# Performance work log

Hardware: AMD Instinct MI355X
Metric: run time of the kernel (lower is better)

Reference implementation:

```python
import jax, jax.numpy as jnp
from jax import lax
import numpy as np

D_MODEL = 2048
BATCH = 4
SEQ = 4096
DEPTH = 4

GRID_W = 64
CTX_LEN = 256
EPS = 1e-6
N_MOD = 6

MLA_HEADS = 8
MLA_NOPE = 128
MLA_ROPE = 64
MLA_V = 128
MLA_QK = MLA_NOPE + MLA_ROPE
Q_LORA = 512
KV_LORA = 256
MLA_WIDTH = MLA_HEADS * MLA_V
ATTN_BLOCK = 128
ROPE_THETA = 10000.0
ROPE_HALF = MLA_ROPE // 2
ROPE_AXIS = MLA_ROPE // 2

GLA_HEADS = 4
GLA_HEAD_K = 128
GLA_HEAD_V = 256
GLA_KEY = GLA_HEADS * GLA_HEAD_K
GLA_WIDTH = GLA_HEADS * GLA_HEAD_V
GK_RANK = 16
GK_NORMALIZER = 16.0
GLA_CHUNK = 64

MIX_WIDTH = MLA_WIDTH + GLA_WIDTH
IN_SPLITS = (Q_LORA, KV_LORA, MLA_ROPE, GLA_KEY, GLA_KEY, GLA_WIDTH, GLA_WIDTH, GK_RANK, GK_RANK)
IN_COLS = sum(IN_SPLITS)

PEER_HEADS = 8
PEER_DKEY = 256
N_KEYS = 128
N_EXPERTS = N_KEYS * N_KEYS
PEER_TOPK = 16
PEER_BLOCK = 128


def rmsnorm(x, g):
    xf = x.astype(jnp.float32)
    y = xf * lax.rsqrt(jnp.mean(xf * xf, axis=-1, keepdims=True) + EPS)
    return (y * g.astype(jnp.float32)).astype(x.dtype)


def modulate(x, g, shift, scale):
    return rmsnorm(x, g) * (1 + scale) + shift


def axial_rope_tables(t, dtype):
    rows = t // GRID_W
    row = jnp.repeat(jnp.arange(rows, dtype=jnp.float32), GRID_W)
    col = jnp.tile(jnp.arange(GRID_W, dtype=jnp.float32), rows)
    inv_freq = 1.0 / (ROPE_THETA ** (jnp.arange(0, ROPE_AXIS, 2, dtype=jnp.float32) / ROPE_AXIS))
    ang = jnp.concatenate([row[:, None] * inv_freq, col[:, None] * inv_freq], axis=-1)
    return jnp.cos(ang).astype(dtype), jnp.sin(ang).astype(dtype)


def apply_rope(x, cos, sin):
    x1, x2 = x[..., :ROPE_HALF], x[..., ROPE_HALF:]
    cos = cos[None, :, None, :]
    sin = sin[None, :, None, :]
    return jnp.concatenate([x1 * cos - x2 * sin, x1 * sin + x2 * cos], axis=-1)


def mixer_projections(h, w_in, q_norm_g, kv_norm_g, w_uq, w_ukv, w_gk2, b_gk, rope):
    b, t, _ = h.shape
    splits = [int(i) for i in np.cumsum(IN_SPLITS[:-1])]
    c_q, c_kv, k_r, gq, gk, gv, gg, lr_f, lr_b = jnp.split(h @ w_in, splits, axis=-1)
    q = (rmsnorm(c_q, q_norm_g) @ w_uq).reshape(b, t, MLA_HEADS, MLA_QK)
    kv = (rmsnorm(c_kv, kv_norm_g) @ w_ukv).reshape(b, t, MLA_HEADS, MLA_NOPE + MLA_V)
    q_nope, q_rope = q[..., :MLA_NOPE], q[..., MLA_NOPE:]
    k_nope, v = kv[..., :MLA_NOPE], kv[..., MLA_NOPE:]
    k_rope = k_r[:, :, None, :]
    if rope is not None:
        cos, sin = rope
        q_rope = apply_rope(q_rope, cos, sin)
        k_rope = apply_rope(k_rope, cos, sin)
    q = jnp.concatenate([q_nope, q_rope], axis=-1)
    k = jnp.concatenate([k_nope, jnp.broadcast_to(k_rope, (b, t, MLA_HEADS, MLA_ROPE))], axis=-1)

    def heads(z, d):
        return z.reshape(b, t, GLA_HEADS, d).transpose(0, 2, 1, 3)

    def log_decay(lr, i):
        z = (lr @ w_gk2[i] + b_gk[i]).astype(jnp.float32)
        return heads(jax.nn.log_sigmoid(z) / GK_NORMALIZER, GLA_HEAD_K)

    gla = (heads(gq, GLA_HEAD_K) * (GLA_HEAD_K ** -0.5), heads(gk, GLA_HEAD_K), heads(gv, GLA_HEAD_V),
           log_decay(lr_f, 0), log_decay(lr_b, 1), gg)
    return (q, k, v), gla


def attend(q, k, v):
    s = jnp.einsum('bqhd,bkhd->bhqk', q, k).astype(jnp.float32) * (MLA_QK ** -0.5)
    p = jax.nn.softmax(s, axis=-1).astype(v.dtype)
    return jnp.einsum('bhqk,bkhd->bqhd', p, v)


def latent_attention(q, k_all, v_all):
    b, t, h, d = q.shape
    nb = t // ATTN_BLOCK
    qb = q.reshape(b, nb, ATTN_BLOCK, h, d).transpose(1, 0, 2, 3, 4)
    ob = lax.map(lambda blk: attend(blk, k_all, v_all), qb)
    return ob.transpose(1, 0, 2, 3, 4).reshape(b, t, h * MLA_V)


def gla_chunked(q, k, v, loga, s0):
    b, h, t, dk = q.shape
    dv = v.shape[-1]
    n = t // GLA_CHUNK
    f32 = jnp.float32
    qc = q.reshape(b, h, n, GLA_CHUNK, dk).astype(f32)
    kc = k.reshape(b, h, n, GLA_CHUNK, dk).astype(f32)
    vc = v.reshape(b, h, n, GLA_CHUNK, dv).astype(f32)
    cum = jnp.cumsum(loga.reshape(b, h, n, GLA_CHUNK, dk).astype(f32), axis=3)
    last = cum[..., -1:, :]
    q_dec = qc * jnp.exp(cum)
    k_dec = kc * jnp.exp(-cum)
    k_end = kc * jnp.exp(last - cum)
    mask = jnp.tril(jnp.ones((GLA_CHUNK, GLA_CHUNK), dtype=bool))
    a = jnp.where(mask, jnp.einsum('bhncd,bhnjd->bhncj', q_dec, k_dec), 0.0)
    o_intra = jnp.einsum('bhncj,bhnje->bhnce', a, vc)
    ds = jnp.einsum('bhncd,bhnce->bhnde', k_end, vc)
    decay = jnp.exp(last[..., 0, :])

    def step(s, inp):
        dec_n, ds_n = inp
        return dec_n[..., None] * s + ds_n, s

    s_final, s_enter = lax.scan(step, s0.astype(f32), (jnp.moveaxis(decay, 2, 0), jnp.moveaxis(ds, 2, 0)))
    s_enter = jnp.moveaxis(s_enter, 0, 2)
    o = o_intra + jnp.einsum('bhncd,bhnde->bhnce', q_dec, s_enter)
    return o.reshape(b, h, t, dv), s_final


def gla_bidirectional(q, k, v, loga_f, loga_b, s0_f, s0_b):
    o_f, s_f = gla_chunked(q, k, v, loga_f, s0_f)
    flip = lambda z: jnp.flip(z, axis=2)
    o_b, s_b = gla_chunked(flip(q), flip(k), flip(v), flip(loga_b), s0_b)
    return o_f + flip(o_b), s_f, s_b


def gla_output(o, gg, norm_g):
    b, h, t, dv = o.shape
    o = rmsnorm(o.transpose(0, 2, 1, 3), norm_g).reshape(b, t, GLA_WIDTH)
    return (o * jax.nn.silu(gg)).astype(gg.dtype)


def token_mixer(h_lat, h_ctx, rope, w_in, q_norm_g, kv_norm_g, w_uq, w_ukv, w_gk2, b_gk,
                gla_norm_g, w_out, ctx_out):
    b, t, _ = h_lat.shape
    (q_l, k_l, v_l), gla_l = mixer_projections(h_lat, w_in, q_norm_g, kv_norm_g, w_uq, w_ukv, w_gk2, b_gk, rope)
    (q_c, k_c, v_c), gla_c = mixer_projections(h_ctx, w_in, q_norm_g, kv_norm_g, w_uq, w_ukv, w_gk2, b_gk, None)
    k_all = jnp.concatenate([k_c, k_l], axis=1)
    v_all = jnp.concatenate([v_c, v_l], axis=1)
    mla_l = latent_attention(q_l, k_all, v_all)
    zeros = jnp.zeros((b, GLA_HEADS, GLA_HEAD_K, GLA_HEAD_V), jnp.float32)
    o_c, s_f, s_b = gla_bidirectional(*gla_c[:5], zeros, zeros)
    o_l, _, _ = gla_bidirectional(*gla_l[:5], s_f, s_b)
    y_lat = jnp.concatenate([mla_l, gla_output(o_l, gla_l[5], gla_norm_g)], axis=-1) @ w_out
    if not ctx_out:
        return y_lat, None
    mla_c = attend(q_c, k_c, v_c).reshape(b, h_ctx.shape[1], MLA_WIDTH)
    y_ctx = jnp.concatenate([mla_c, gla_output(o_c, gla_c[5], gla_norm_g)], axis=-1) @ w_out
    return y_lat, y_ctx


def peer_block(h, w_query, sub_keys, expert_u, expert_v):
    m = h.shape[0]
    q = (h @ w_query).reshape(m, PEER_HEADS, 2, PEER_DKEY // 2)
    s1 = jnp.einsum('mhd,hkd->mhk', q[:, :, 0], sub_keys[0]).astype(jnp.float32)
    s2 = jnp.einsum('mhd,hkd->mhk', q[:, :, 1], sub_keys[1]).astype(jnp.float32)
    s1t, i1 = lax.top_k(s1, PEER_TOPK)
    s2t, i2 = lax.top_k(s2, PEER_TOPK)
    cand = (s1t[..., :, None] + s2t[..., None, :]).reshape(m, PEER_HEADS, PEER_TOPK * PEER_TOPK)
    cand_idx = (i1[..., :, None] * N_KEYS + i2[..., None, :]).reshape(m, PEER_HEADS, PEER_TOPK * PEER_TOPK)
    top_s, pos = lax.top_k(cand, PEER_TOPK)
    idx = jnp.take_along_axis(cand_idx, pos, axis=-1)
    gate = jax.nn.softmax(top_s, axis=-1).astype(h.dtype)
    act = jax.nn.gelu(jnp.einsum('mhkd,md->mhk', expert_u[idx], h)) * gate
    return jnp.einsum('mhk,mhkd->md', act, expert_v[idx])


def peer(h, w_query, sub_keys, expert_u, expert_v):
    b, t, d = h.shape
    hb = h.reshape(-1, PEER_BLOCK, d)
    out = lax.map(lambda blk: peer_block(blk, w_query, sub_keys, expert_u, expert_v), hb)
    return out.reshape(b, t, d)


def setup_inputs(seed: int = 0) -> dict:
    key = jax.random.key(seed)
    ks = jax.random.split(key, 22)
    f32 = jnp.float32
    nrm = lambda k, shape, s: jax.random.normal(k, shape, f32) * s
    gain = lambda k, shape: 1.0 + 0.02 * jax.random.normal(k, shape, f32)
    L, D = DEPTH, D_MODEL
    return {
        'x': nrm(ks[0], (BATCH, SEQ, D), 1.0),
        'c': nrm(ks[1], (BATCH, D), 1.0),
        'ctx': nrm(ks[2], (BATCH, CTX_LEN, D), 1.0),
        'c_ctx': nrm(ks[3], (D,), 1.0),
        'w_ada': nrm(ks[4], (L, D, N_MOD * D), 0.5 * D ** -0.5),
        'b_ada': nrm(ks[5], (L, N_MOD * D), 0.02),
        'norm_mix_g': gain(ks[6], (L, D)),
        'norm_ffn_g': gain(ks[7], (L, D)),
        'w_in': nrm(ks[8], (L, D, IN_COLS), D ** -0.5),
        'q_norm_g': gain(ks[9], (L, Q_LORA)),
        'kv_norm_g': gain(ks[10], (L, KV_LORA)),
        'w_uq': nrm(ks[11], (L, Q_LORA, MLA_HEADS * MLA_QK), Q_LORA ** -0.5),
        'w_ukv': nrm(ks[12], (L, KV_LORA, MLA_HEADS * (MLA_NOPE + MLA_V)), KV_LORA ** -0.5),
        'w_gk2': nrm(ks[13], (L, 2, GK_RANK, GLA_KEY), GK_RANK ** -0.5),
        'b_gk': nrm(ks[14], (L, 2, GLA_KEY), 0.1),
        'gla_norm_g': gain(ks[15], (L, GLA_HEAD_V)),
        'w_out': nrm(ks[16], (L, MIX_WIDTH, D), MIX_WIDTH ** -0.5),
        'w_query': nrm(ks[17], (L, D, PEER_HEADS * PEER_DKEY), D ** -0.5),
        'sub_keys': nrm(ks[18], (L, 2, PEER_HEADS, N_KEYS, PEER_DKEY // 2), (PEER_DKEY // 2) ** -0.5),
        'expert_u': nrm(ks[19], (L, N_EXPERTS, D), D ** -0.5),
        'expert_v': nrm(ks[20], (L, N_EXPERTS, D), D ** -0.5),
# ... rest of the reference not shown
```

## Files before the change

kernel.hip:

```cpp
#include <hip/hip_runtime.h>
#include <cstdio>
#include <cstdint>

#ifndef MK_MULTI
#define MK_MULTI 0
#endif

#define GAS __attribute__((address_space(1)))
#define LAS __attribute__((address_space(3)))
typedef unsigned short bf16_t;
typedef short bf16x8 __attribute__((ext_vector_type(8)));
typedef short s16x4 __attribute__((ext_vector_type(4)));
typedef float f32x2 __attribute__((ext_vector_type(2)));
typedef float f32x4 __attribute__((ext_vector_type(4)));
typedef float f32x16 __attribute__((ext_vector_type(16)));
typedef unsigned u32x2 __attribute__((ext_vector_type(2)));
typedef unsigned u32x4 __attribute__((ext_vector_type(4)));
typedef __bf16 bf16v2 __attribute__((ext_vector_type(2)));
typedef unsigned u32x6 __attribute__((ext_vector_type(6)));
typedef float f32x32 __attribute__((ext_vector_type(32)));
typedef __bf16 bf16x32v __attribute__((ext_vector_type(32)));
typedef unsigned u32x16 __attribute__((ext_vector_type(16)));

constexpr int DM = 2048, NB = 4, SEQ = 4096, CTX = 256, RPB = SEQ + CTX, NTOK = NB * RPB, DEPTH = 4;
// ... 27 lines not shown
constexpr size_t WS_H = WS_XRES + (size_t)NTOK * DM * 4;
constexpr size_t WS_P = WS_H + (size_t)NTOK * DM * 2;
constexpr size_t WS_SIDE = WS_P + (size_t)NTOK * PW * 2;
constexpr size_t WS_Q = WS_SIDE + (size_t)NTOK * SIDEW * 4;
constexpr size_t WS_KV = WS_Q + (size_t)NTOK * 1536 * 2;
constexpr size_t WS_KR = WS_KV + (size_t)NTOK * 2048 * 2;
constexpr size_t WS_MIX = WS_KR + (size_t)NTOK * 64 * 2;
constexpr size_t WS_QDEC = WS_MIX + (size_t)NTOK * DM * 2;
constexpr size_t WS_OINTRA = WS_QDEC + (size_t)NGU * 2 * 64 * 128 * 2;
constexpr size_t WS_DS = WS_OINTRA + (size_t)NTOK * 1024 * 4;
constexpr size_t WS_DEC = WS_DS + (size_t)2 * 16 * NCH * 32768 * 2;
constexpr size_t WS_SENT = WS_DEC + al256((size_t)2 * 16 * NCH * 128 * 4);
constexpr size_t WS_QP = WS_SENT + (size_t)2 * 16 * NCH * 32768 * 2;
constexpr size_t WS_IDX = WS_QP + (size_t)NTOK * DM * 2;
constexpr size_t WS_GATE = WS_IDX + (size_t)NTOK * 128 * 4;
constexpr size_t WS_END = WS_GATE + (size_t)NTOK * 128 * 4;

constexpr int CW_DBG = 8;
constexpr int CW_BAR = 4096;
constexpr int CW_RND = 8192;

constexpr int LDS_BYTES = 163840;
constexpr int LDS_CTL_OFF = LDS_BYTES - 256;

__device__ __forceinline__ unsigned cvt_pk(float lo, float hi) { unsigned r; asm volatile("v_cvt_pk_bf16_f32 %0, %1, %2" : "=v"(r) : "v"(lo), "v"(hi)); return r; }
__device__ __forceinline__ unsigned cvt_pk_safe(float lo, float hi) { const f32x2 v = {lo, hi}; const bf16v2 b = __builtin_convertvector(v, bf16v2); return __builtin_bit_cast(unsigned, b); }
__device__ __forceinline__ unsigned cvt_pk_asm(float lo, float hi) { unsigned r; asm volatile("v_cvt_pk_bf16_f32 %0, %1, %2" : "=v"(r) : "v"(lo), "v"(hi)); return r; }
__device__ __forceinline__ float bflo(unsigned w) { return __builtin_bit_cast(float, w << 16); }
__device__ __forceinline__ float bfhi(unsigned w) { return __builtin_bit_cast(float, w & 0xffff0000u); }
__device__ __forceinline__ float bf2f(bf16_t b) { return __builtin_bit_cast(float, (unsigned)b << 16); }
__device__ __forceinline__ bf16_t f2bf_safe(float f) { return (bf16_t)(cvt_pk_safe(f, 0.f) & 0xffffu); }
__device__ __forceinline__ bf16_t f2bf(float f) { return (bf16_t)(cvt_pk(f, 0.f) & 0xffffu); }
#define DPP_I(v, ctrl) __builtin_amdgcn_update_dpp(0, (v), (ctrl), 0xF, 0xF, true)
__device__ __forceinline__ int shx_i(int v, int o) {
    switch (o) {
    case 1: return DPP_I(v, 0xB1);
    case 2: return DPP_I(v, 0x4E);
    case 4: return DPP_I(DPP_I(v, 0x1B), 0x141);
    case 8: return DPP_I(v, 0x128);
    default: return __shfl_xor(v, o);
    }
}
__device__ __forceinline__ float shx_f(float v, int o) { return __builtin_bit_cast(float, shx_i(__builtin_bit_cast(int, v), o)); }
#define DPP_F(v, ctrl) __builtin_bit_cast(float, DPP_I(__builtin_bit_cast(int, (v)), (ctrl)))
#define RL_F(v, l) __builtin_bit_cast(float, __builtin_amdgcn_readlane(__builtin_bit_cast(int, (v)), (l)))
__device__ __forceinline__ float wave_sum(float v) {
    v += DPP_F(v, 0xB1); v += DPP_F(v, 0x4E); v += DPP_F(v, 0x141); v += DPP_F(v, 0x140);
    return (RL_F(v, 0) + RL_F(v, 16)) + (RL_F(v, 32) + RL_F(v, 48));
}
__device__ __forceinline__ float wave_max(float v) {
    v = fmaxf(v, DPP_F(v, 0xB1)); v = fmaxf(v, DPP_F(v, 0x4E)); v = fmaxf(v, DPP_F(v, 0x141)); v = fmaxf(v, DPP_F(v, 0x140));
    return fmaxf(fmaxf(RL_F(v, 0), RL_F(v, 16)), fmaxf(RL_F(v, 32), RL_F(v, 48)));
}
__device__ __forceinline__ int wave_sum_i(int v) {
    v += DPP_I(v, 0xB1); v += DPP_I(v, 0x4E); v += DPP_I(v, 0x141); v += DPP_I(v, 0x140);
    return (__builtin_amdgcn_readlane(v, 0) + __builtin_amdgcn_readlane(v, 16)) + (__builtin_amdgcn_readlane(v, 32) + __builtin_amdgcn_readlane(v, 48));
}
__device__ __forceinline__ int crow(int r, int hi) { return (r & 3) + 8 * (r >> 2) + 4 * hi; }
__device__ __forceinline__ int modrow(int r) { const int b = r / RPB; return (r - b * RPB) < CTX ? 4 : b; }
__device__ __forceinline__ int lane_id() { int l; asm volatile("v_mbcnt_lo_u32_b32 %0, -1, 0\n\tv_mbcnt_hi_u32_b32 %0, -1, %0" : "=&v"(l)); return l; }
#define LDS_WAIT() asm volatile("s_waitcnt lgkmcnt(0)" ::: "memory")
#define VM_WAIT() asm volatile("s_waitcnt vmcnt(0)" ::: "memory")
#define SBAR() __builtin_amdgcn_sched_barrier(0)
#define LAUNDER_G(p) do { GAS unsigned char* _g = (GAS unsigned char*)(p); asm volatile("" : "+s"(_g)); (p) = (unsigned char*)_g; } while (0)

namespace pg8 {
#define PG8_LAS __attribute__((address_space(3)))
typedef unsigned short bf16_t;
typedef short bf16x8 __attribute__((ext_vector_type(8)));
typedef float f32x4 __attribute__((ext_vector_type(4)));
typedef unsigned u32x4 __attribute__((ext_vector_type(4)));
constexpr int BM = 256, BK = 64, HALF = 128, HTB = HALF * BK * 2  , STAGE_BYTES = 8 * HTB, NXCD = 8, WGM = 8;

// ... 379 lines not shown
            if (r < I_IN) {
                bf16_t* mainp = (bf16_t*)(ws + WS_WIN) + (size_t)l * PW * DM; bf16_t* sidep = (bf16_t*)(ws + WS_WSIDE) + (size_t)l * SIDEW * DM;
                transpose_item(A.in(8) + (size_t)l * DM * 3936, DM, 3936, r, scr, lane, [=](int n) -> bf16_t* {
                    return n < 768 ? mainp + (size_t)n * DM : n < 832 ? sidep + (size_t)(n - 768) * DM : n < 3904 ? mainp + (size_t)(n - 64) * DM : sidep + (size_t)(64 + n - 3904) * DM; });
                continue; }
            r -= I_IN;
            if (r < I_UQ) {
                bf16_t* dst = (bf16_t*)(ws + WS_WUQ) + (size_t)l * 1536 * 512;
                transpose_item(A.in(11) + (size_t)l * 512 * 1536, 512, 1536, r, scr, lane, [=](int n) -> bf16_t* {
                    const int hh = n / 192, j = n - hh * 192; const int jn = j < 128 ? j : (j < 160 ? 128 + 2 * (j - 128) : 128 + 2 * (j - 160) + 1); return dst + (size_t)(hh * 192 + jn) * 512; });
                continue; }
            r -= I_UQ;
            if (r < I_UKV) { bf16_t* dst = (bf16_t*)(ws + WS_WUKV) + (size_t)l * 2048 * 256;
                transpose_item(A.in(12) + (size_t)l * 256 * 2048, 256, 2048, r, scr, lane, [=](int n) -> bf16_t* { return dst + (size_t)n * 256; }); continue; }
            r -= I_UKV;
            if (r < I_SQ) { bf16_t* dst = (bf16_t*)(ws + WS_WOUT) + (size_t)l * DM * DM;
                transpose_item(A.in(16) + (size_t)l * DM * DM, DM, DM, r, scr, lane, [=](int n) -> bf16_t* { return dst + (size_t)n * DM; }); continue; }
            r -= I_SQ;
            { bf16_t* dst = (bf16_t*)(ws + WS_WQRY) + (size_t)l * DM * DM;
                transpose_item(A.in(17) + (size_t)l * DM * DM, DM, DM, r, scr, lane, [=](int n) -> bf16_t* { return dst + (size_t)n * DM; }); }
        }
    }
    {
        const size_t gt = (size_t)bid * NTHR + tid, NT = (size_t)G * NTHR;
        {
            const int gw = bid * NWAVES + wave, NGW = G * NWAVES;
            for (int rr = gw; rr < 2 * DEPTH * NEXP; rr += NGW) { const bool isu = rr < DEPTH * NEXP; const int row = isu ? rr : rr - DEPTH * NEXP;
                const float* src = (isu ? A.in(19) : A.in(20)) + (size_t)row * DM;
                f32x4 x[8]; float ss = 0.f;
#pragma unroll
                for (int i = 0; i < 8; ++i) { x[i] = *(const f32x4*)(src + (lane + 64 * i) * 4); ss += (x[i].x * x[i].x + x[i].y * x[i].y) + (x[i].z * x[i].z + x[i].w * x[i].w); }
                ss = wave_sum(ss); const float rms = sqrtf(ss * (1.0f / DM));
                u32x4 p; float sc;
                if (isu) { sc = rms > 0.f ? rms * (1.0f / 3.0f) : 1.0f; const float inv = 1.0f / sc;
#pragma unroll
                    for (int w = 0; w < 4; ++w) { const f32x4 a = x[2 * w], c = x[2 * w + 1]; const float av[4] = {a.x, a.y, a.z, a.w}, cv[4] = {c.x, c.y, c.z, c.w}; unsigned d = 0u;
#pragma unroll
                        for (int b = 0; b < 4; ++b) { const int n0 = (int)fminf(fmaxf(floorf(av[b] * inv + 8.0f), 0.f), 15.f), n1 = (int)fminf(fmaxf(floorf(cv[b] * inv + 8.0f), 0.f), 15.f);
                            d |= ((unsigned)n0 << (8 * b)) | ((unsigned)n1 << (8 * b + 4)); }
                        p[w] = d; }
                } else { sc = rms > 0.f ? rms * 0.5f : 1.0f; const float inv = 1.0f / sc;
#pragma unroll
                    for (int w = 0; w < 4; ++w) { const f32x4 a = x[2 * w], c = x[2 * w + 1]; unsigned d = 0u;
#define Q4C(v) fminf(fmaxf((v) * inv, -6.0f), 6.0f)
                        d = __builtin_amdgcn_cvt_scalef32_pk_fp4_f32(d, Q4C(a.x), Q4C(a.y), 1.0f, 0); d = __builtin_amdgcn_cvt_scalef32_pk_fp4_f32(d, Q4C(a.z), Q4C(a.w), 1.0f, 1);
                        d = __builtin_amdgcn_cvt_scalef32_pk_fp4_f32(d, Q4C(c.x), Q4C(c.y), 1.0f, 2); d = __builtin_amdgcn_cvt_scalef32_pk_fp4_f32(d, Q4C(c.z), Q4C(c.w), 1.0f, 3);
#undef Q4C
                        p[w] = d; } }
                unsigned char* dst = ws + (isu ? WS_EU : WS_EV) + (size_t)row * EROW;
                *(u32x4*)(dst + lane * 16) = p;
                if (lane == 0) ((float*)(ws + (isu ? WS_SU : WS_SV)))[row] = sc; } }
        const size_t s8 = (size_t)DEPTH * 2 * 8 * 128 * 128 / 8;
        for (size_t i = gt; i < s8; i += NT) { const float* src = A.in(18) + i * 8;
            const f32x4 a = *(const f32x4*)src, b = *(const f32x4*)(src + 4); u32x4 o; o.x = cvt_pk(a.x, a.y); o.y = cvt_pk(a.z, a.w); o.z = cvt_pk(b.x, b.y); o.w = cvt_pk(b.z, b.w);
            *(u32x4*)((bf16_t*)(ws + WS_SUBK) + i * 8) = o; }
        float* cosT = (float*)(ws + WS_ROPE); float* sinT = cosT + SEQ * 32;
        for (size_t i = gt; i < (size_t)SEQ * 32; i += NT) { const int t = (int)(i >> 5), a = (int)(i & 31), m = a & 15; const int pos = a < 16 ? (t >> 6) : (t & 63);
            const float inv = 1.0f / powf(10000.0f, (float)(2 * m) / 32.0f); const float ang = (float)pos * inv; cosT[i] = cosf(ang); sinT[i] = sinf(ang); }
    }
}

__device__ __forceinline__ void p0b(const Ptrs& A, int wave, int bid, int G) { asm volatile("" : "+s"(wave)); const int lane = lane_id();
    unsigned char* ws = A.ws(); LAUNDER_G(ws); const int gw = bid + G * wave, NGW = G * NWAVES;
    const float* MOD = (const float*)(ws + WS_MOD);
    for (int r = gw; r < NTOK; r += NGW) {
        const int b = r / RPB, j = r - b * RPB; const float* src = j < CTX ? A.in(2) + ((size_t)b * CTX + j) * DM : A.in(0) + ((size_t)b * SEQ + (j - CTX)) * DM;
        float v[4][8]; row_load_f32(src, lane, v); row_store_f32((float*)(ws + WS_XRES) + (size_t)r * DM, lane, v);
        const float rstd = row_rstd(v); const float* mp = MOD + (size_t)(j < CTX ? 4 : b) * NMOD;
        norm_mod_store(v, rstd, A.in(6), mp, mp + DM, (bf16_t*)(ws + WS_H) + (size_t)r * DM, lane);
    }
}

__device__ __forceinline__ void side_gemm(const Ptrs& A, LAS unsigned char* L, int l, int wave, int bid, int G) { asm volatile("" : "+s"(wave)); const int lane = lane_id(); const int tid = wave * 64 + lane;
// ... 593 lines not shown
#pragma unroll
            for (int sl = 1; sl < 13; ++sl) best = ck[sl] > best ? ck[sl] : best;
#pragma unroll
            for (int o = 1; o < 4; o <<= 1) { const unsigned ob = (unsigned)shx_i((int)best, o); best = ob > best ? ob : best; }
#pragma unroll
            for (int sl = 0; sl < 13; ++sl) ck[sl] = ck[sl] == best ? 0u : ck[sl];
            if ((pass >> 2) == q) win[pass & 3] = best;
        }
        float sm[4]; int ex_idx[4];
#pragma unroll
        for (int w = 0; w < 4; ++w) { const int n = 63 - (int)(win[w] & 63u); const int code = TAB[n]; const int i = code >> 4, j = code & 15;
            sm[w] = TV[(tok * 2) * 16 + i] + TV[(tok * 2 + 1) * 16 + j]; ex_idx[w] = TI[(tok * 2) * 16 + i] * 128 + TI[(tok * 2 + 1) * 16 + j]; }
        const float mx = DPP_F(sm[0], 0x00);
        float ex[4], den = 0.f;
#pragma unroll
        for (int w = 0; w < 4; ++w) { ex[w] = __expf(sm[w] - mx); den += ex[w]; }
        den += shx_f(den, 1); den += shx_f(den, 2);
        const float inv = 1.0f / den;
        int* IDX = (int*)(ws + WS_IDX) + (size_t)(r0 + tok) * 128 + h * 16 + 4 * q; float* GATE = (float*)(ws + WS_GATE) + (size_t)(r0 + tok) * 128 + h * 16 + 4 * q;
        *(u32x4*)IDX = (u32x4){(unsigned)ex_idx[0], (unsigned)ex_idx[1], (unsigned)ex_idx[2], (unsigned)ex_idx[3]};
        *(f32x4*)GATE = (f32x4){ex[0] * inv, ex[1] * inv, ex[2] * inv, ex[3] * inv};
    }
    __syncthreads();
    }
}

__device__ __forceinline__ float gelu_tanh(float x) { const float y = 0.7978845608028654f * (x + 0.044715f * x * x * x); const float t = 1.f - 2.f * __builtin_amdgcn_rcpf(__expf(2.f * y) + 1.f); return 0.5f * x * (1.f + t); }
#ifndef PEER_NEB
#define PEER_NEB 4
#endif
#ifndef PEER_NEC
#define PEER_NEC 4
#endif
template <int NTK>
__device__ __forceinline__ void peer_tokens(const Ptrs& A, unsigned char* ws, const int (&rows)[NTK], int l, int lane) {
    constexpr int NE = PEER_NEB / NTK, NEC = PEER_NEC / NTK;
    const unsigned char* EU = ws + WS_EU + (size_t)l * NEXP * EROW; const unsigned char* EV = ws + WS_EV + (size_t)l * NEXP * EROW;
    const float* SU = (const float*)(ws + WS_SU) + (size_t)l * NEXP; const float* SV = (const float*)(ws + WS_SV) + (size_t)l * NEXP;
    const float* MOD = (const float*)(ws + WS_MOD);
    int hq[NTK][8]; float hoff[NTK]; float out[NTK][32]; unsigned k_lo[NTK], k_hi[NTK]; float g_lo[NTK], g_hi[NTK], s_lo[NTK], s_hi[NTK];
    { const int lane = lane_id();
#pragma unroll
    for (int t = 0; t < NTK; ++t) { const int r = rows[t];
        const bf16_t* hrow = (const bf16_t*)(ws + WS_H) + (size_t)r * DM;
        u32x2 hb[8]; float am = 0.f;
#pragma unroll
        for (int i = 0; i < 8; ++i) { hb[i] = *(const u32x2*)(hrow + (lane + 64 * i) * 4);
            am = fmaxf(am, fmaxf(fmaxf(fabsf(bflo(hb[i].x)), fabsf(bfhi(hb[i].x))), fmaxf(fabsf(bflo(hb[i].y)), fabsf(bfhi(hb[i].y))))); }
        am = wave_max(am);
        const float hs = am > 0.f ? am * (1.0f / 127.0f) : 1.0f, hinv = 1.0f / hs; int hsum = 0;
#pragma unroll
        for (int i = 0; i < 8; ++i) { const int q0 = (int)rintf(bflo(hb[i].x) * hinv), q1 = (int)rintf(bfhi(hb[i].x) * hinv), q2 = (int)rintf(bflo(hb[i].y) * hinv), q3 = (int)rintf(bfhi(hb[i].y) * hinv);
            hsum += (q0 + q1) + (q2 + q3);
            hq[t][i] = (int)(((unsigned)q0 & 255u) | (((unsigned)q1 & 255u) << 8) | (((unsigned)q2 & 255u) << 16) | ((unsigned)q3 << 24)); }
        hsum = wave_sum_i(hsum);
        hoff[t] = 7.5f * (float)hsum;
        const int* ip = (const int*)(ws + WS_IDX) + (size_t)r * 128; const float* gp = (const float*)(ws + WS_GATE) + (size_t)r * 128;
        const int i_lo = ip[lane], i_hi = ip[64 + lane]; g_lo[t] = gp[lane] * SV[i_lo]; g_hi[t] = gp[64 + lane] * SV[i_hi]; s_lo[t] = SU[i_lo] * hs; s_hi[t] = SU[i_hi] * hs;
        unsigned kl = ((unsigned)i_lo << 7) | (unsigned)lane, kh = ((unsigned)i_hi << 7) | (unsigned)(64 + lane);
#pragma unroll
        for (int k = 2; k <= 128; k <<= 1)
#pragma unroll
            for (int d = k >> 1; d > 0; d >>= 1) {
                if (d == 64) { const unsigned a = kl < kh ? kl : kh, c = kl < kh ? kh : kl; kl = a; kh = c; }
                else { const unsigned o0 = (unsigned)shx_i((int)kl, d), o1 = (unsigned)shx_i((int)kh, d);
                    const bool up0 = k == 128 ? true : (k == 64 ? true : ((lane & k) == 0)), up1 = k == 128 ? true : (k == 64 ? false : ((lane & k) == 0));
                    const bool lowhalf = (lane & d) == 0;
                    const unsigned mn0 = kl < o0 ? kl : o0, mx0 = kl < o0 ? o0 : kl, mn1 = kh < o1 ? kh : o1, mx1 = kh < o1 ? o1 : kh;
                    kl = (lowhalf == up0) ? mn0 : mx0; kh = (lowhalf == up1) ? mn1 : mx1; } }
        k_lo[t] = kl; k_hi[t] = kh;
#pragma unroll
        for (int jj = 0; jj < 32; ++jj) out[t][jj] = 0.f;
    }
    }
    const unsigned l16 = (unsigned)lane_id() * 16u;
    float a_lo[NTK], a_hi[NTK];
    {
        int sa_lo[NTK], sa_hi[NTK];
#pragma unroll
        for (int t = 0; t < NTK; ++t) { sa_lo[t] = 0; sa_hi[t] = 0; }
        constexpr int NU = 8 / NTK;
        for (int k0 = 0; k0 < 128; k0 += NU) {
            u32x4 ua[NTK][NU];
#pragma unroll
            for (int t = 0; t < NTK; ++t)
#pragma unroll
                for (int k = 0; k < NU; ++k) { const int kk = k0 + k;
                    const int e = (int)((unsigned)__builtin_amdgcn_readlane((int)(kk < 64 ? k_lo[t] : k_hi[t]), kk & 63) >> 7);
                    ua[t][k] = *(const u32x4*)((EU + (size_t)e * EROW) + l16); }
#pragma unroll
            for (int sub = 0; sub < NU; sub += 4 / NTK) {
                constexpr int NC = 4 / NTK; int si[NTK][NC];
#pragma unroll
                for (int t = 0; t < NTK; ++t)
#pragma unroll
                    for (int k = 0; k < NC; ++k) { const u32x4 pa = ua[t][sub + k]; const unsigned pw[4] = {pa.x, pa.y, pa.z, pa.w};
                        int a0 = 0, a1 = 0;
#pragma unroll
                        for (int w = 0; w < 4; ++w) { a0 = __builtin_amdgcn_sdot4((int)(pw[w] & 0x0F0F0F0Fu), hq[t][2 * w], a0, false); a1 = __builtin_amdgcn_sdot4((int)((pw[w] >> 4) & 0x0F0F0F0Fu), hq[t][2 * w + 1], a1, false); }
                        si[t][k] = a0 + a1; }
#define PEER_DPP_STEP(ctrl) _Pragma("unroll") for (int t = 0; t < NTK; ++t) _Pragma("unroll") for (int k = 0; k < NC; ++k) si[t][k] += __builtin_amdgcn_update_dpp(0, si[t][k], ctrl, 0xF, 0xF, true);
                PEER_DPP_STEP(0xB1) PEER_DPP_STEP(0x4E) PEER_DPP_STEP(0x141) PEER_DPP_STEP(0x140)
#undef PEER_DPP_STEP
#pragma unroll
                for (int t = 0; t < NTK; ++t)
#pragma unroll
                    for (int k = 0; k < NC; ++k) { const int kk = k0 + sub + k;
                        const int tot = (__builtin_amdgcn_readlane(si[t][k], 0) + __builtin_amdgcn_readlane(si[t][k], 16)) + (__builtin_amdgcn_readlane(si[t][k], 32) + __builtin_amdgcn_readlane(si[t][k], 48));
                        const int wl = kk & 63;
                        unsigned keep;
                        if (kk < 64) asm volatile("s_mov_b32 %1, m0\n\ts_mov_b32 m0, %3\n\tv_writelane_b32 %0, %2, m0\n\ts_mov_b32 m0, %1" : "+v"(sa_lo[t]), "=&s"(keep) : "s"(tot), "s"(wl));
                        else asm volatile("s_mov_b32 %1, m0\n\ts_mov_b32 m0, %3\n\tv_writelane_b32 %0, %2, m0\n\ts_mov_b32 m0, %1" : "+v"(sa_hi[t]), "=&s"(keep) : "s"(tot), "s"(wl)); }
                __builtin_amdgcn_sched_barrier(0);
            }
        }
        const int lane = lane_id();
#pragma unroll
        for (int t = 0; t < NTK; ++t) {
            const int ps_lo = (int)(k_lo[t] & 127u), ps_hi = (int)(k_hi[t] & 127u);
#define BPF(idx, v) __builtin_bit_cast(float, __builtin_amdgcn_ds_bpermute(((idx) & 63) << 2, __builtin_bit_cast(int, (v))))
            const float su_l0 = BPF(ps_lo, s_lo[t]), su_l1 = BPF(ps_lo, s_hi[t]), su_h0 = BPF(ps_hi, s_lo[t]), su_h1 = BPF(ps_hi, s_hi[t]);
            const float gt_l0 = BPF(ps_lo, g_lo[t]), gt_l1 = BPF(ps_lo, g_hi[t]), gt_h0 = BPF(ps_hi, g_lo[t]), gt_h1 = BPF(ps_hi, g_hi[t]);
#undef BPF
            const float su_l = ps_lo < 64 ? su_l0 : su_l1, su_h = ps_hi < 64 ? su_h0 : su_h1, gt_l = ps_lo < 64 ? gt_l0 : gt_l1, gt_h = ps_hi < 64 ? gt_h0 : gt_h1;
            a_lo[t] = gelu_tanh(((float)sa_lo[t] - hoff[t]) * su_l) * gt_l;
            a_hi[t] = gelu_tanh(((float)sa_hi[t] - hoff[t]) * su_h) * gt_h; }
        (void)lane;
    }
    {
        constexpr int NV = 8 / NTK;
        for (int k0 = 0; k0 < 128; k0 += NV) {
            u32x4 va[NTK][NV];
#pragma unroll
            for (int t = 0; t < NTK; ++t)
#pragma unroll
                for (int k = 0; k < NV; ++k) { const int kk = k0 + k;
                    const int e = (int)((unsigned)__builtin_amdgcn_readlane((int)(kk < 64 ? k_lo[t] : k_hi[t]), kk & 63) >> 7);
                    va[t][k] = *(const u32x4*)((EV + (size_t)e * EROW) + l16); }
#pragma unroll
            for (int t = 0; t < NTK; ++t)
#pragma unroll
                for (int k = 0; k < NV; ++k) { const int kk = k0 + k; if (((t * NV + k) & 1) == 0) __builtin_amdgcn_sched_barrier(0);
                    const float act = __builtin_bit_cast(float, __builtin_amdgcn_readlane(__builtin_bit_cast(int, kk < 64 ? a_lo[t] : a_hi[t]), kk & 63));
                    const u32x4 pa = va[t][k]; const unsigned pw[4] = {pa.x, pa.y, pa.z, pa.w};
#pragma unroll
                    for (int w = 0; w < 4; ++w) {
                        const f32x2 f0 = __builtin_amdgcn_cvt_scalef32_pk_f32_fp4(pw[w], 1.0f, 0), f1 = __builtin_amdgcn_cvt_scalef32_pk_f32_fp4(pw[w], 1.0f, 1), f2 = __builtin_amdgcn_cvt_scalef32_pk_f32_fp4(pw[w], 1.0f, 2), f3 = __builtin_amdgcn_cvt_scalef32_pk_f32_fp4(pw[w], 1.0f, 3);
                        out[t][8 * w + 0] = fmaf(act, f0.x, out[t][8 * w + 0]); out[t][8 * w + 1] = fmaf(act, f0.y, out[t][8 * w + 1]); out[t][8 * w + 2] = fmaf(act, f1.x, out[t][8 * w + 2]); out[t][8 * w + 3] = fmaf(act, f1.y, out[t][8 * w + 3]);
                        out[t][8 * w + 4] = fmaf(act, f2.x, out[t][8 * w + 4]); out[t][8 * w + 5] = fmaf(act, f2.y, out[t][8 * w + 5]); out[t][8 * w + 6] = fmaf(act, f3.x, out[t][8 * w + 6]); out[t][8 * w + 7] = fmaf(act, f3.y, out[t][8 * w + 7]); } }
        }
    }
    const int lane_e = lane_id();
#pragma unroll
    for (int t = 0; t < NTK; ++t) { const int r = rows[t]; const int b = r / RPB, j = r - b * RPB; const bool isctx = j < CTX;
        float* xrow = (float*)(ws + WS_XRES) + (size_t)r * DM; const int mr = isctx ? 4 : b;
        const float* gf = MOD + ((size_t)l * 5 + mr) * NMOD + 5 * DM;
        float ss = 0.f;
#pragma unroll
        for (int i = 0; i < 8; ++i) { const int col = (lane_e + 64 * i) * 4; const f32x4 g4 = *(const f32x4*)(gf + col); f32x4 x4 = *(const f32x4*)(xrow + col);
            x4.x += g4.x * out[t][4 * i]; x4.y += g4.y * out[t][4 * i + 1]; x4.z += g4.z * out[t][4 * i + 2]; x4.w += g4.w * out[t][4 * i + 3];
            out[t][4 * i] = x4.x; out[t][4 * i + 1] = x4.y; out[t][4 * i + 2] = x4.z; out[t][4 * i + 3] = x4.w;
            ss += (x4.x * x4.x + x4.y * x4.y) + (x4.z * x4.z + x4.w * x4.w); }
        ss = wave_sum(ss); const float rstd = 1.0f / sqrtf(ss * (1.0f / DM) + EPS);
        if (l < DEPTH - 1) {
            const float* mp = MOD + ((size_t)(l + 1) * 5 + mr) * NMOD; const float* gn = A.in(6) + (l + 1) * DM; bf16_t* hw = (bf16_t*)(ws + WS_H) + (size_t)r * DM;
#pragma unroll
            for (int i = 0; i < 8; ++i) { const int col = (lane_e + 64 * i) * 4;
                *(f32x4*)(xrow + col) = (f32x4){out[t][4 * i], out[t][4 * i + 1], out[t][4 * i + 2], out[t][4 * i + 3]};
                const f32x4 g4 = *(const f32x4*)(gn + col), sh = *(const f32x4*)(mp + col), sc = *(const f32x4*)(mp + DM + col);
                *(u32x2*)(hw + col) = (u32x2){cvt_pk((out[t][4 * i] * rstd * g4.x) * (1.f + sc.x) + sh.x, (out[t][4 * i + 1] * rstd * g4.y) * (1.f + sc.y) + sh.y),
                                              cvt_pk((out[t][4 * i + 2] * rstd * g4.z) * (1.f + sc.z) + sh.z, (out[t][4 * i + 3] * rstd * g4.w) * (1.f + sc.w) + sh.w)}; }
        } else {
            float* orow = A.out() + ((size_t)b * SEQ + (j - CTX)) * DM; const float* fg = A.in(21);
#pragma unroll
            for (int i = 0; i < 8; ++i) { const int col = (lane_e + 64 * i) * 4; const f32x4 g4 = *(const f32x4*)(fg + col);
                *(f32x4*)(orow + col) = (f32x4){out[t][4 * i] * rstd * g4.x, out[t][4 * i + 1] * rstd * g4.y, out[t][4 * i + 2] * rstd * g4.z, out[t][4 * i + 3] * rstd * g4.w}; }
        }
    }
}
#ifndef PEER_NTK
#define PEER_NTK 2
#endif
__device__ __forceinline__ void peer_rows(const Ptrs& A, LAS unsigned char* L, unsigned xcc, int l, int wave, int bid, int G) { asm volatile("" : "+s"(wave));
    unsigned char* ws = A.ws(); LAUNDER_G(ws); const int gw = bid + G * wave, NGW = G * NWAVES;
    for (int r = gw; r < NTOK; ) {
        const int lane = lane_id();
        int rr[3] = {-1, -1, -1}; int n = 0;
#pragma unroll
        for (int t = 0; t < PEER_NTK; ++t) { while (r < NTOK && rr[t] < 0) { if (!(l == DEPTH - 1 && (r % RPB) < CTX)) { rr[t] = r; ++n; } r += NGW; } }
        if (n == 0) break;
        if (PEER_NTK >= 3 && n == 3) { const int rows[3] = {rr[0], rr[1], rr[2]}; peer_tokens<3>(A, ws, rows, l, lane); }
        else if (PEER_NTK >= 2 && n >= 2) { const int rows[2] = {rr[0], rr[1]}; peer_tokens<2>(A, ws, rows, l, lane); }
        else { const int rows[1] = {rr[0]}; peer_tokens<1>(A, ws, rows, l, lane); }
    }
}

__device__ __forceinline__ void norm2_rows(const Ptrs& A, int l, int wave, int bid, int G) { asm volatile("" : "+s"(wave)); const int lane = lane_id();
    unsigned char* ws = A.ws(); LAUNDER_G(ws); const int gw = bid + G * wave, NGW = G * NWAVES; const float* MOD = (const float*)(ws + WS_MOD);
    for (int r = gw; r < NTOK; r += NGW) {
        float v[4][8]; row_load_f32((const float*)(ws + WS_XRES) + (size_t)r * DM, lane, v);
        const float rstd = row_rstd(v); const float* mp = MOD + ((size_t)l * 5 + modrow(r)) * NMOD;
        norm_mod_store(v, rstd, A.in(7) + l * DM, mp + 3 * DM, mp + 4 * DM, (bf16_t*)(ws + WS_H) + (size_t)r * DM, lane);
    }
}

constexpr int PH_P0A = 0, PH_P0B = 1, PH_L0 = 2, NPL = 9, N_PHASES = PH_L0 + DEPTH * NPL;
__global__ void __launch_bounds__(NTHR, 2) mk_fwd(Args args) {
    extern __shared__ __attribute__((aligned(16))) unsigned char lds_raw[];
    LAS unsigned char* L = (LAS unsigned char*)lds_raw;
    const int wave = __builtin_amdgcn_readfirstlane(threadIdx.x >> 6), bid = blockIdx.x, G = gridDim.x;
    if (wave == 0) { const int ln = lane_id(); if (ln < 16) ((LAS unsigned*)(L + LDS_CTL_OFF))[ln] = 0u;
        if (ln == 0) { LAS unsigned long long* pt = (LAS unsigned long long*)(L + LDS_CTL_OFF + 64);
#pragma unroll
            for (int i = 0; i < 22; ++i) pt[i] = (unsigned long long)(uintptr_t)args.in[i];
            pt[22] = (unsigned long long)(uintptr_t)args.out; pt[23] = (unsigned long long)(uintptr_t)args.ws; } }
    __syncthreads();
    const Ptrs PT{L};
    unsigned* ctl = (unsigned*)(PT.ws() + WS_CTL);
    XcdBarrier bar; bar.bar = ctl + CW_BAR; bar.x = 0; bar.st = nullptr; bar.wv = (unsigned)wave;
#if !MK_MULTI
    bar = xcd_barrier_post(ctl + CW_BAR, (volatile LAS unsigned*)(L + LDS_CTL_OFF) + 8);
    bar.wv = (unsigned)wave;
#endif
    const int lo = args.ph_lo, hi = args.ph_hi;
#ifndef PH_MASK
#define PH_MASK 0x7ff
// ... 164 lines not shown
```

Measured before the change: 8.426 ms.

## Compute PEER expert-U scores with FP4 scaled MFMA instead of int8 sdot4

Switches the PEER up-projection scoring from per-lane int4×int8 sdot4 dot products with DPP reductions to scaled 16x16x128 FP4 MFMA instructions. The activation is encoded as two FP4 terms (a main value plus a residual scaled by 4) staged in LDS, and expert U weights are re-quantised to FP4 E2M1 instead of offset int4. The aim is to move the dominant gather-and-dot cost onto the matrix cores and drop the cross-lane reduction chains. The trade-off is extra LDS traffic, a different quantisation error, and the loss of the three-token path.

```diff
diff --git a/kernel.hip b/kernel.hip
--- a/kernel.hip
+++ b/kernel.hip
@@ -83,13 +83,14 @@
 __device__ __forceinline__ bf16_t f2bf_safe(float f) { return (bf16_t)(cvt_pk_safe(f, 0.f) & 0xffffu); }
 __device__ __forceinline__ bf16_t f2bf(float f) { return (bf16_t)(cvt_pk(f, 0.f) & 0xffffu); }
 #define DPP_I(v, ctrl) __builtin_amdgcn_update_dpp(0, (v), (ctrl), 0xF, 0xF, true)
+__device__ __forceinline__ int lane_id();
 __device__ __forceinline__ int shx_i(int v, int o) {
     switch (o) {
     case 1: return DPP_I(v, 0xB1);
     case 2: return DPP_I(v, 0x4E);
     case 4: return DPP_I(DPP_I(v, 0x1B), 0x141);
     case 8: return DPP_I(v, 0x128);
-    default: return __shfl_xor(v, o);
+    default: return __builtin_amdgcn_ds_bpermute((lane_id() ^ o) << 2, v);
     }
 }
 __device__ __forceinline__ float shx_f(float v, int o) { return __builtin_bit_cast(float, shx_i(__builtin_bit_cast(int, v), o)); }
@@ -535,13 +536,14 @@
                 for (int i = 0; i < 8; ++i) { x[i] = *(const f32x4*)(src + (lane + 64 * i) * 4); ss += (x[i].x * x[i].x + x[i].y * x[i].y) + (x[i].z * x[i].z + x[i].w * x[i].w); }
                 ss = wave_sum(ss); const float rms = sqrtf(ss * (1.0f / DM));
                 u32x4 p; float sc;
-                if (isu) { sc = rms > 0.f ? rms * (1.0f / 3.0f) : 1.0f; const float inv = 1.0f / sc;
-#pragma unroll
-                    for (int w = 0; w < 4; ++w) { const f32x4 a = x[2 * w], c = x[2 * w + 1]; const float av[4] = {a.x, a.y, a.z, a.w}, cv[4] = {c.x, c.y, c.z, c.w}; unsigned d = 0u;
-#pragma unroll
-                        for (int b = 0; b < 4; ++b) { const int n0 = (int)fminf(fmaxf(floorf(av[b] * inv + 8.0f), 0.f), 15.f), n1 = (int)fminf(fmaxf(floorf(cv[b] * inv + 8.0f), 0.f), 15.f);
-                            d |= ((unsigned)n0 << (8 * b)) | ((unsigned)n1 << (8 * b + 4)); }
-                        p[w] = d; }
+                if (isu) { sc = rms > 0.f ? rms * 0.5f : 1.0f; const float inv = 1.0f / sc;
+#define Q4C(v) fminf(fmaxf((v) * inv, -6.0f), 6.0f)
+                    LAS unsigned short* xs = (LAS unsigned short*)(L + wave * 16384);
+#pragma unroll
+                    for (int i = 0; i < 8; ++i) { unsigned d = 0u; d = __builtin_amdgcn_cvt_scalef32_pk_fp4_f32(d, Q4C(x[i].x), Q4C(x[i].y), 1.0f, 0); d = __builtin_amdgcn_cvt_scalef32_pk_fp4_f32(d, Q4C(x[i].z), Q4C(x[i].w), 1.0f, 1);
+                        xs[lane + 64 * i] = (unsigned short)d; }
+#undef Q4C
+                    p = *(const LAS u32x4*)(L + wave * 16384 + lane * 16);
                 } else { sc = rms > 0.f ? rms * 0.5f : 1.0f; const float inv = 1.0f / sc;
 #pragma unroll
                     for (int w = 0; w < 4; ++w) { const f32x4 a = x[2 * w], c = x[2 * w + 1]; unsigned d = 0u;
@@ -1201,13 +1203,17 @@
 #ifndef PEER_NEC
 #define PEER_NEC 4
 #endif
+typedef int i32x4 __attribute__((ext_vector_type(4)));
+typedef int i32x8 __attribute__((ext_vector_type(8)));
+constexpr int PEER_H4 = 0;
+static_assert(PEER_H4 + NWAVES * 4096 <= LDS_CTL_OFF, "peer LDS map");
 template <int NTK>
-__device__ __forceinline__ void peer_tokens(const Ptrs& A, unsigned char* ws, const int (&rows)[NTK], int l, int lane) {
+__device__ __forceinline__ void peer_tokens(const Ptrs& A, unsigned char* ws, LAS unsigned char* HL, const int (&rows)[NTK], int l, int lane) {
     constexpr int NE = PEER_NEB / NTK, NEC = PEER_NEC / NTK;
     const unsigned char* EU = ws + WS_EU + (size_t)l * NEXP * EROW; const unsigned char* EV = ws + WS_EV + (size_t)l * NEXP * EROW;
     const float* SU = (const float*)(ws + WS_SU) + (size_t)l * NEXP; const float* SV = (const float*)(ws + WS_SV) + (size_t)l * NEXP;
     const float* MOD = (const float*)(ws + WS_MOD);
-    int hq[NTK][8]; float hoff[NTK]; float out[NTK][32]; unsigned k_lo[NTK], k_hi[NTK]; float g_lo[NTK], g_hi[NTK], s_lo[NTK], s_hi[NTK];
+    float out[NTK][32]; unsigned k_lo[NTK], k_hi[NTK]; float g_lo[NTK], g_hi[NTK], s_lo[NTK], s_hi[NTK];
     { const int lane = lane_id();
 #pragma unroll
     for (int t = 0; t < NTK; ++t) { const int r = rows[t];
@@ -1217,13 +1223,14 @@
         for (int i = 0; i < 8; ++i) { hb[i] = *(const u32x2*)(hrow + (lane + 64 * i) * 4);
             am = fmaxf(am, fmaxf(fmaxf(fabsf(bflo(hb[i].x)), fabsf(bfhi(hb[i].x))), fmaxf(fabsf(bflo(hb[i].y)), fabsf(bfhi(hb[i].y))))); }
         am = wave_max(am);
-        const float hs = am > 0.f ? am * (1.0f / 127.0f) : 1.0f, hinv = 1.0f / hs; int hsum = 0;
-#pragma unroll
-        for (int i = 0; i < 8; ++i) { const int q0 = (int)rintf(bflo(hb[i].x) * hinv), q1 = (int)rintf(bfhi(hb[i].x) * hinv), q2 = (int)rintf(bflo(hb[i].y) * hinv), q3 = (int)rintf(bfhi(hb[i].y) * hinv);
-            hsum += (q0 + q1) + (q2 + q3);
-            hq[t][i] = (int)(((unsigned)q0 & 255u) | (((unsigned)q1 & 255u) << 8) | (((unsigned)q2 & 255u) << 16) | ((unsigned)q3 << 24)); }
-        hsum = wave_sum_i(hsum);
-        hoff[t] = 7.5f * (float)hsum;
+        const float hs = am > 0.f ? am * (1.0f / 6.0f) : 1.0f, hinv = 1.0f / hs;
+        LAS unsigned char* H4 = HL + t * 2048;
+#pragma unroll
+        for (int i = 0; i < 8; ++i) { const float y0 = bflo(hb[i].x) * hinv, y1 = bfhi(hb[i].x) * hinv, y2 = bflo(hb[i].y) * hinv, y3 = bfhi(hb[i].y) * hinv;
+            unsigned c1 = 0u; c1 = __builtin_amdgcn_cvt_scalef32_pk_fp4_f32(c1, y0, y1, 1.0f, 0); c1 = __builtin_amdgcn_cvt_scalef32_pk_fp4_f32(c1, y2, y3, 1.0f, 1);
+            const f32x2 d01 = __builtin_amdgcn_cvt_scalef32_pk_f32_fp4(c1, 1.0f, 0), d23 = __builtin_amdgcn_cvt_scalef32_pk_f32_fp4(c1, 1.0f, 1);
+            unsigned c2 = 0u; c2 = __builtin_amdgcn_cvt_scalef32_pk_fp4_f32(c2, 4.0f * (y0 - d01.x), 4.0f * (y1 - d01.y), 1.0f, 0); c2 = __builtin_amdgcn_cvt_scalef32_pk_fp4_f32(c2, 4.0f * (y2 - d23.x), 4.0f * (y3 - d23.y), 1.0f, 1);
+            *(LAS unsigned short*)(H4 + (lane + 64 * i) * 2) = (unsigned short)c1; *(LAS unsigned short*)(H4 + 1024 + (lane + 64 * i) * 2) = (unsigned short)c2; }
         const int* ip = (const int*)(ws + WS_IDX) + (size_t)r * 128; const float* gp = (const float*)(ws + WS_GATE) + (size_t)r * 128;
         const int i_lo = ip[lane], i_hi = ip[64 + lane]; g_lo[t] = gp[lane] * SV[i_lo]; g_hi[t] = gp[64 + lane] * SV[i_hi]; s_lo[t] = SU[i_lo] * hs; s_hi[t] = SU[i_hi] * hs;
         unsigned kl = ((unsigned)i_lo << 7) | (unsigned)lane, kh = ((unsigned)i_hi << 7) | (unsigned)(64 + lane);
@@ -1248,39 +1255,29 @@
         int sa_lo[NTK], sa_hi[NTK];
 #pragma unroll
         for (int t = 0; t < NTK; ++t) { sa_lo[t] = 0; sa_hi[t] = 0; }
-        constexpr int NU = 8 / NTK;
-        for (int k0 = 0; k0 < 128; k0 += NU) {
-            u32x4 ua[NTK][NU];
-#pragma unroll
-            for (int t = 0; t < NTK; ++t)
-#pragma unroll
-                for (int k = 0; k < NU; ++k) { const int kk = k0 + k;
-                    const int e = (int)((unsigned)__builtin_amdgcn_readlane((int)(kk < 64 ? k_lo[t] : k_hi[t]), kk & 63) >> 7);
-                    ua[t][k] = *(const u32x4*)((EU + (size_t)e * EROW) + l16); }
-#pragma unroll
-            for (int sub = 0; sub < NU; sub += 4 / NTK) {
-                constexpr int NC = 4 / NTK; int si[NTK][NC];
-#pragma unroll
-                for (int t = 0; t < NTK; ++t)
-#pragma unroll
-                    for (int k = 0; k < NC; ++k) { const u32x4 pa = ua[t][sub + k]; const unsigned pw[4] = {pa.x, pa.y, pa.z, pa.w};
-                        int a0 = 0, a1 = 0;
-#pragma unroll
-                        for (int w = 0; w < 4; ++w) { a0 = __builtin_amdgcn_sdot4((int)(pw[w] & 0x0F0F0F0Fu), hq[t][2 * w], a0, false); a1 = __builtin_amdgcn_sdot4((int)((pw[w] >> 4) & 0x0F0F0F0Fu), hq[t][2 * w + 1], a1, false); }
-                        si[t][k] = a0 + a1; }
-#define PEER_DPP_STEP(ctrl) _Pragma("unroll") for (int t = 0; t < NTK; ++t) _Pragma("unroll") for (int k = 0; k < NC; ++k) si[t][k] += __builtin_amdgcn_update_dpp(0, si[t][k], ctrl, 0xF, 0xF, true);
-                PEER_DPP_STEP(0xB1) PEER_DPP_STEP(0x4E) PEER_DPP_STEP(0x141) PEER_DPP_STEP(0x140)
-#undef PEER_DPP_STEP
-#pragma unroll
-                for (int t = 0; t < NTK; ++t)
-#pragma unroll
-                    for (int k = 0; k < NC; ++k) { const int kk = k0 + sub + k;
-                        const int tot = (__builtin_amdgcn_readlane(si[t][k], 0) + __builtin_amdgcn_readlane(si[t][k], 16)) + (__builtin_amdgcn_readlane(si[t][k], 32) + __builtin_amdgcn_readlane(si[t][k], 48));
-                        const int wl = kk & 63;
-                        unsigned keep;
-                        if (kk < 64) asm volatile("s_mov_b32 %1, m0\n\ts_mov_b32 m0, %3\n\tv_writelane_b32 %0, %2, m0\n\ts_mov_b32 m0, %1" : "+v"(sa_lo[t]), "=&s"(keep) : "s"(tot), "s"(wl));
-                        else asm volatile("s_mov_b32 %1, m0\n\ts_mov_b32 m0, %3\n\tv_writelane_b32 %0, %2, m0\n\ts_mov_b32 m0, %1" : "+v"(sa_hi[t]), "=&s"(keep) : "s"(tot), "s"(wl)); }
+#pragma unroll 1
+        for (int grp = 0; grp < 8; ++grp) {
+#pragma unroll
+            for (int t = 0; t < NTK; ++t) { const int ln = lane_id();
+                const unsigned kreg = grp < 4 ? k_lo[t] : k_hi[t];
+                const int e_m = (int)((unsigned)__builtin_amdgcn_ds_bpermute((16 * (grp & 3) + (ln & 15)) << 2, (int)kreg) >> 7);
+                const unsigned char* up = EU + (size_t)e_m * EROW + (ln >> 4) * 16;
+                i32x4 ua[16];
+#pragma unroll
+                for (int ks = 0; ks < 16; ++ks) ua[ks] = *(const i32x4*)(up + ks * 64);
+                f32x4 acc = {0.f, 0.f, 0.f, 0.f};
+#pragma unroll
+                for (int ks = 0; ks < 16; ++ks) { if ((ks & 1) == 0) __builtin_amdgcn_sched_barrier(0);
+                    const LAS unsigned char* hp = HL + t * 2048 + ks * 64 + (ln >> 4) * 16; const i32x4 b1 = *(const LAS i32x4*)hp, b2 = *(const LAS i32x4*)(hp + 1024);
+                    const i32x8 Aop = {ua[ks].x, ua[ks].y, ua[ks].z, ua[ks].w, 0, 0, 0, 0}, B1 = {b1.x, b1.y, b1.z, b1.w, 0, 0, 0, 0}, B2 = {b2.x, b2.y, b2.z, b2.w, 0, 0, 0, 0};
+                    acc = __builtin_amdgcn_mfma_scale_f32_16x16x128_f8f6f4(Aop, B1, acc, 4, 4, 0, 0x7F7F7F7F, 0, 0x7F7F7F7F);
+                    acc = __builtin_amdgcn_mfma_scale_f32_16x16x128_f8f6f4(Aop, B2, acc, 4, 4, 0, 0x7F7F7F7F, 0, 0x7D7D7D7D); }
                 __builtin_amdgcn_sched_barrier(0);
+                const float af[4] = {acc[0], acc[1], acc[2], acc[3]};
+#pragma unroll
+                for (int m = 0; m < 16; ++m) { const int tot = __builtin_amdgcn_readlane(__builtin_bit_cast(int, af[m & 3]), 16 * (m >> 2)); const int wl = 16 * (grp & 3) + m; unsigned keep;
+                    if (grp < 4) asm volatile("s_mov_b32 %1, m0\n\ts_mov_b32 m0, %3\n\tv_writelane_b32 %0, %2, m0\n\ts_mov_b32 m0, %1" : "+v"(sa_lo[t]), "=&s"(keep) : "s"(tot), "s"(wl));
+                    else asm volatile("s_mov_b32 %1, m0\n\ts_mov_b32 m0, %3\n\tv_writelane_b32 %0, %2, m0\n\ts_mov_b32 m0, %1" : "+v"(sa_hi[t]), "=&s"(keep) : "s"(tot), "s"(wl)); }
             }
         }
         const int lane = lane_id();
@@ -1292,8 +1289,8 @@
             const float gt_l0 = BPF(ps_lo, g_lo[t]), gt_l1 = BPF(ps_lo, g_hi[t]), gt_h0 = BPF(ps_hi, g_lo[t]), gt_h1 = BPF(ps_hi, g_hi[t]);
 #undef BPF
             const float su_l = ps_lo < 64 ? su_l0 : su_l1, su_h = ps_hi < 64 ? su_h0 : su_h1, gt_l = ps_lo < 64 ? gt_l0 : gt_l1, gt_h = ps_hi < 64 ? gt_h0 : gt_h1;
-            a_lo[t] = gelu_tanh(((float)sa_lo[t] - hoff[t]) * su_l) * gt_l;
-            a_hi[t] = gelu_tanh(((float)sa_hi[t] - hoff[t]) * su_h) * gt_h; }
+            a_lo[t] = gelu_tanh(__builtin_bit_cast(float, sa_lo[t]) * su_l) * gt_l;
+            a_hi[t] = gelu_tanh(__builtin_bit_cast(float, sa_hi[t]) * su_h) * gt_h; }
         (void)lane;
     }
     {
@@ -1358,9 +1355,9 @@
 #pragma unroll
         for (int t = 0; t < PEER_NTK; ++t) { while (r < NTOK && rr[t] < 0) { if (!(l == DEPTH - 1 && (r % RPB) < CTX)) { rr[t] = r; ++n; } r += NGW; } }
         if (n == 0) break;
-        if (PEER_NTK >= 3 && n == 3) { const int rows[3] = {rr[0], rr[1], rr[2]}; peer_tokens<3>(A, ws, rows, l, lane); }
-        else if (PEER_NTK >= 2 && n >= 2) { const int rows[2] = {rr[0], rr[1]}; peer_tokens<2>(A, ws, rows, l, lane); }
-        else { const int rows[1] = {rr[0]}; peer_tokens<1>(A, ws, rows, l, lane); }
+        LAS unsigned char* HL = L + PEER_H4 + wave * 4096;
+        if (n >= 2) { const int rows[2] = {rr[0], rr[1]}; peer_tokens<2>(A, ws, HL, rows, l, lane); }
+        else { const int rows[1] = {rr[0]}; peer_tokens<1>(A, ws, HL, rows, l, lane); }
     }
 }
 
```

Result: no change. 8.374 ms (-0.6%).
